# Optimization experiments

Hardware: AMD Instinct MI355X
Metric: run time of the kernel (lower is better)

The kernel has to match this reference:

```python
"""Hybrid decoder trunk: DEPTH layers of a single pre-RMSNorm mixer sub-layer with two
parallel token-mixer branches merged Griffin-style by per-channel sigmoid gates.

Branch A: chunked gMLP spatial gating (chunks of 128, masked lower-triangular 128x128
position-mixing matrix per channel group), Mamba-style SiLU gate path.
Branch B: LongNet-style dilated causal attention with patterns (128,1),(512,4),(2048,16),
keys gathered by stride, per-pattern outputs combined by softmax denominators, ALiBi
distance penalty, Mamba-style SiLU gate path.

Inputs: x (BATCH, SEQ, D_MODEL) plus stacked per-layer parameters.
Output: (BATCH, SEQ, D_MODEL).
"""
import jax, jax.numpy as jnp
from jax import lax

D_MODEL = 1024
BATCH = 8
SEQ = 2048
DEPTH = 4

CHUNK = 128
A_WIDTH = D_MODEL
A_GROUPS = 8
A_GROUP_DIM = A_WIDTH // A_GROUPS
N_HEADS = 16
HEAD_DIM = 64
B_WIDTH = N_HEADS * HEAD_DIM
DILATED_PATTERNS = ((128, 1), (512, 4), (2048, 16))
BLOCK = 128
N_BRANCHES = 2
EPS = 1e-6
NEG_INF = -1e30
IN_COLS = 3 * A_WIDTH + 4 * B_WIDTH + N_BRANCHES * D_MODEL


def rmsnorm(x, g):
    xf = x.astype(jnp.float32)
    y = xf * lax.rsqrt(jnp.mean(xf * xf, axis=-1, keepdims=True) + EPS)
    return (y * g.astype(jnp.float32)).astype(x.dtype)


def chunked_spatial_gating(u, v, w_s, b_s, g_v):
    """u, v: (B, S, A_WIDTH); w_s: (A_GROUPS, CHUNK, CHUNK); b_s: (A_GROUPS, CHUNK)."""
    Bn, S, _ = v.shape
    v = rmsnorm(v, g_v)
    vc = v.reshape(Bn, S // CHUNK, CHUNK, A_GROUPS, A_GROUP_DIM)
    causal = jnp.tril(jnp.ones((CHUNK, CHUNK), dtype=bool))
    w = jnp.where(causal[None], w_s, 0).astype(v.dtype)
    mixed = jnp.einsum('gts,bcsgd->bctgd', w, vc) + b_s.T[None, None, :, :, None]
    return u * mixed.reshape(Bn, S, A_WIDTH)


def dilated_pattern(q, k, v, slopes, window, dilation):
    """Causal dilated window attention. q,k,v: (B, H, S, Dh) float32.
    Query t attends to keys t - j*dilation, j = 0..window//dilation.
    Returns normalised output (B,H,S,Dh), row max (B,H,S), denominator (B,H,S)."""
    Bn, H, S, Dh = q.shape
    L = S // dilation
    nback = window // dilation
    nb = -(-L // BLOCK)
    pad = nb * BLOCK - L

    def to_blocks(t):
        t = t.reshape(Bn, H, L, dilation, Dh).transpose(0, 1, 3, 2, 4)
        t = jnp.pad(t, ((0, 0), (0, 0), (0, 0), (0, pad), (0, 0)))
        return t.reshape(Bn, H, dilation, nb, BLOCK, Dh)

    qb, kb, vb = to_blocks(q), to_blocks(k), to_blocks(v)

    def with_prev(t):
        prev = jnp.pad(t, ((0, 0), (0, 0), (0, 0), (1, 0), (0, 0), (0, 0)))[:, :, :, :-1]
        return jnp.concatenate([prev, t], axis=4)

    kw, vw = with_prev(kb), with_prev(vb)
    qpos = jnp.arange(BLOCK)[:, None] + BLOCK
    kpos = jnp.arange(2 * BLOCK)[None, :]
    dist = qpos - kpos
    key_idx = (jnp.arange(nb)[:, None, None] - 1) * BLOCK + kpos[None]
    valid = (dist >= 0) & (dist <= nback) & (key_idx >= 0)

    s = jnp.einsum('bhrnqd,bhrnkd->bhrnqk', qb, kw) * (Dh ** -0.5)
    s = s - slopes[None, :, None, None, None, None] * (dist * dilation).astype(jnp.float32)
    s = jnp.where(valid[None, None, None], s, NEG_INF)
    m = jnp.max(s, axis=-1)
    p = jnp.exp(s - m[..., None])
    l = jnp.sum(p, axis=-1)
    o = jnp.einsum('bhrnqk,bhrnkd->bhrnqd', p, vw) / l[..., None]

    def from_blocks(t):
        t = t.reshape(Bn, H, dilation, nb * BLOCK, *t.shape[5:])[:, :, :, :L]
        t = jnp.moveaxis(t, 2, 3)
        return t.reshape(Bn, H, S, *t.shape[4:])

    return from_blocks(o), from_blocks(m), from_blocks(l)


def dilated_attention(q, k, v):
    """q, k, v: (B, S, B_WIDTH) -> (B, S, B_WIDTH). Mixture of dilations weighted by
    softmax denominators (LongNet), with ALiBi penalties on token distance."""
    Bn, S, _ = q.shape
    heads = lambda t: t.astype(jnp.float32).reshape(Bn, S, N_HEADS, HEAD_DIM).transpose(0, 2, 1, 3)
    qh, kh, vh = heads(q), heads(k), heads(v)
    slopes = 2.0 ** (-8.0 * jnp.arange(1, N_HEADS + 1, dtype=jnp.float32) / N_HEADS)
    outs = [dilated_pattern(qh, kh, vh, slopes, w, d) for (w, d) in DILATED_PATTERNS]
    m_all = jnp.max(jnp.stack([m for (_, m, _) in outs]), axis=0)
    alphas = [l * jnp.exp(m - m_all) for (_, m, l) in outs]
    num = sum(a[..., None] * o for a, (o, _, _) in zip(alphas, outs))
    o = num / sum(alphas)[..., None]
    return o.transpose(0, 2, 1, 3).reshape(Bn, S, B_WIDTH).astype(q.dtype)


def setup_inputs(seed: int = 0) -> dict:
    key = jax.random.key(seed)
    ks = jax.random.split(key, 10)
    f32 = jnp.float32
    x = jax.random.normal(ks[0], (BATCH, SEQ, D_MODEL), f32)
    g_norm = 1.0 + 0.05 * jax.random.normal(ks[1], (DEPTH, D_MODEL), f32)
    w_in = jax.random.normal(ks[2], (DEPTH, D_MODEL, IN_COLS), f32) * D_MODEL ** -0.5
    w_s = jax.random.normal(ks[3], (DEPTH, A_GROUPS, CHUNK, CHUNK), f32) * CHUNK ** -0.5
    b_s = 1.0 + 0.1 * jax.random.normal(ks[4], (DEPTH, A_GROUPS, CHUNK), f32)
    g_v = 1.0 + 0.05 * jax.random.normal(ks[5], (DEPTH, A_WIDTH), f32)
    w_proj_a = jax.random.normal(ks[6], (DEPTH, A_WIDTH, D_MODEL), f32) * A_WIDTH ** -0.5
    w_proj_b = jax.random.normal(ks[7], (DEPTH, B_WIDTH, D_MODEL), f32) * B_WIDTH ** -0.5
    w_out = jax.random.normal(ks[8], (DEPTH, D_MODEL, D_MODEL), f32) * D_MODEL ** -0.5
    g_final = 1.0 + 0.05 * jax.random.normal(ks[9], (D_MODEL,), f32)
    return {"x": x, "g_norm": g_norm, "w_in": w_in, "w_s": w_s, "b_s": b_s, "g_v": g_v,
            "w_proj_a": w_proj_a, "w_proj_b": w_proj_b, "w_out": w_out, "g_final": g_final}


def reference(x, g_norm, w_in, w_s, b_s, g_v, w_proj_a, w_proj_b, w_out, g_final):
    splits = [A_WIDTH, 2 * A_WIDTH, 3 * A_WIDTH,
              3 * A_WIDTH + B_WIDTH, 3 * A_WIDTH + 2 * B_WIDTH,
              3 * A_WIDTH + 3 * B_WIDTH, 3 * A_WIDTH + 4 * B_WIDTH]
    for layer in range(DEPTH):
        h = rmsnorm(x, g_norm[layer])
        proj = h @ w_in[layer]
        a_u, a_v, a_gate, q, k, v, b_gate, gate_logits = jnp.split(proj, splits, axis=-1)
        y_a = chunked_spatial_gating(jax.nn.gelu(a_u), jax.nn.gelu(a_v),
                                     w_s[layer], b_s[layer], g_v[layer]) * jax.nn.silu(a_gate)
        y_b = dilated_attention(q, k, v) * jax.nn.silu(b_gate)
        g_a, g_b = jnp.split(jax.nn.sigmoid(gate_logits), N_BRANCHES, axis=-1)
        merged = g_a * (y_a @ w_proj_a[layer]) + g_b * (y_b @ w_proj_b[layer])
        x = x + merged @ w_out[layer]
    return rmsnorm(x, g_final)
```

## Files before the change

### kernel.hip

```cpp
#include <hip/hip_runtime.h>
#include <hip/hip_cooperative_groups.h>
#include <cstdio>
#include <cstdint>
namespace cg = cooperative_groups;
#ifndef DUP
#define DUP 0
#endif
#ifndef MK_MULTI
#define MK_MULTI 0
#endif
namespace pg8 {
#define PG8_LAS __attribute__((address_space(3)))
typedef unsigned short bf16_t;
typedef short bf16x8 __attribute__((ext_vector_type(8)));
typedef float f32x4 __attribute__((ext_vector_type(4)));
typedef unsigned u32x4 __attribute__((ext_vector_type(4)));
constexpr int BM = 256, BK = 64, HALF = 128, HTB = HALF * BK * 2  , STAGE_BYTES = 8 * HTB, NXCD = 8, WGM = 8;

__host__ __device__ __forceinline__ int lds_byte(int r, int c) { const int st = (r >> 4) * 2 + (c >> 5), rr = r & 15, cc = c & 31, ob = rr * 64 + cc * 2; return st * 1024 + (ob ^ (((ob >> 9) & 1) << 5)); }
__host__ __device__ __forceinline__ void stage_rc(int b, int& R, int& C) { const int st = b / 1024, sb = b % 1024, swz = sb ^ (((sb >> 9) & 1) << 5); R = (st >> 1) * 16 + swz / 64; C = (st & 1) * 32 + (swz % 64) / 2; }
__host__ __device__ __forceinline__ int perm32(int rho) { const int n = rho >> 4, i = rho & 15; return 8 * (i >> 2) + 4 * n + (i & 3); }

struct Unit { int pm, pn; };
struct Gemm { const bf16_t* A; const bf16_t* Bt; int M, N, K; };

struct StaticOrder {
    int nM, nN, nwg, G, c;
    __host__ __device__ void init(int M, int N, int G_, int c_) { nM = M / BM; nN = N / BM; nwg = nM * nN; G = G_; c = c_; }
    __host__ __device__ bool next(int i, Unit& u) const {
        const long L = (long)i * G + c; if (L >= nwg) return false;
        int wgid = (int)L; { const int q = nwg / NXCD, r = nwg % NXCD, xcd = wgid % NXCD, off = wgid / NXCD; wgid = (xcd < r ? xcd * (q + 1) : r * (q + 1) + (xcd - r) * q) + off; }
        const int nig = WGM * nN, gid = wgid / nig, fm = gid * WGM, gsz = (nM - fm) < WGM ? (nM - fm) : WGM;
        u.pm = fm + ((wgid % nig) % gsz); u.pn = (wgid % nig) / gsz; return true;
    }
    __device__ __forceinline__ void a_ready(const Unit&) const {}
    __device__ __forceinline__ void done(const Unit&) const {}
};
__device__ __forceinline__ unsigned cvt_pk_bf16(float lo, float hi) { unsigned r; asm volatile("v_cvt_pk_bf16_f32 %0, %1, %2" : "=v"(r) : "v"(lo), "v"(hi)); return r; }
template <class Epi, class Sched, bool ALIGN_EPI = false, bool SP2 = false>
__device__ __forceinline__ void gemm_phase(PG8_LAS unsigned char* lds, const Gemm g, const Sched& S, const Epi& E) {
    int tid = threadIdx.x; asm volatile("" : "+v"(tid));
    const int wid = __builtin_amdgcn_readfirstlane(tid >> 6), lane = tid & 63, wr = wid >> 2, wc = wid & 3, fr = lane & 15, fq = lane >> 4;
    const int K = g.K, nt = K / BK;
    unsigned voffA[2], voffB[2];
#pragma unroll
    for (int i = 0; i < 2; ++i) { int R, C; stage_rc(tid * 16 + i * 8192, R, C); const int Rb = Epi::PERM ? ((R & ~31) + perm32(R & 31)) : R;
        voffA[i] = (unsigned)(R * K + C) * 2u; voffB[i] = (unsigned)(Rb * K + C) * 2u; }
    const size_t kstep = (size_t)(BK * 2);
    const size_t hstep = (size_t)HALF * K * 2;
    const size_t tstep = 2 * hstep;
    const unsigned ldsw = (unsigned)wid * 1024u;
    const int aoff = lds_byte(wr * 64 + fr, fq * 8), boff = lds_byte(wc * 32 + fr, fq * 8);
#define PG8_SA(b, h) (((b) * 2 + (h)) * HTB)
#define PG8_SB(b, h) ((4 + (b) * 2 + (h)) * HTB)
#define PG8_STAGE(bufoff, gbase, voff) do { _Pragma("unroll") for (int _i = 0; _i < 2; ++_i) \
        __builtin_amdgcn_global_load_lds((const unsigned*)((const char*)(gbase) + (voff)[_i]), (PG8_LAS unsigned*)(lds + (bufoff) + ldsw + _i * 8192), 16, 0, 0); } while (0)
#define PG8_LDA(dst, b, h) do { _Pragma("unroll") for (int m = 0; m < 4; ++m) _Pragma("unroll") for (int k = 0; k < 2; ++k) dst[m][k] = *(const PG8_LAS bf16x8*)(lds + PG8_SA(b, h) + aoff + m * 2048 + k * 1024); } while (0)
#define PG8_LDB(dst, b, h) do { _Pragma("unroll") for (int n = 0; n < 2; ++n) _Pragma("unroll") for (int k = 0; k < 2; ++k) dst[n][k] = *(const PG8_LAS bf16x8*)(lds + PG8_SB(b, h) + boff + n * 2048 + k * 1024); } while (0)
#define PG8_MMA(ai, bj, At, Bt) do { __builtin_amdgcn_s_setprio(1); _Pragma("unroll") for (int m = 0; m < 4; ++m) _Pragma("unroll") for (int n = 0; n < 2; ++n) _Pragma("unroll") for (int k = 0; k < 2; ++k) \
        acc[ai][bj][m][n] = __builtin_amdgcn_mfma_f32_16x16x32_bf16(Bt[n][k], At[m][k], acc[ai][bj][m][n], 0, 0, 0); __builtin_amdgcn_s_setprio(0); } while (0)
#define PG8_WAIT_V(n) asm volatile("s_waitcnt vmcnt(" #n ")" ::: "memory")
#define PG8_WAIT_L(n) asm volatile("s_waitcnt lgkmcnt(" #n ")" ::: "memory")
#define PG8_BAR __builtin_amdgcn_s_barrier()
#define PG8_SCHED __builtin_amdgcn_sched_barrier(0)
    Unit cur, nxt; int ui = 0;
    if (!S.next(0, cur)) return;
    f32x4 acc[2][2][4][2];
#pragma unroll
    for (int a = 0; a < 2; ++a)
#pragma unroll
        for (int b = 0; b < 2; ++b)
#pragma unroll
            for (int m = 0; m < 4; ++m)
#pragma unroll
                for (int n = 0; n < 2; ++n) acc[a][b][m][n] = (f32x4){0.f, 0.f, 0.f, 0.f};
    bf16x8 At[4][2], B0[2][2], B1[2][2];
    const char* cA = (const char*)g.A + (size_t)cur.pm * tstep; const char* cB = (const char*)g.Bt + (size_t)cur.pn * tstep;
    S.a_ready(cur);
    if constexpr (SP2) {
        PG8_STAGE(PG8_SB(0, 0), cB, voffB); PG8_STAGE(PG8_SB(0, 1), cB + hstep, voffB); PG8_STAGE(PG8_SA(0, 0), cA, voffA); PG8_STAGE(PG8_SA(0, 1), cA + hstep, voffA);
        if (wr == 1) PG8_BAR;
        PG8_WAIT_V(2); PG8_BAR;
        PG8_STAGE(PG8_SB(1, 0), cB + kstep, voffB); PG8_STAGE(PG8_SA(1, 0), cA + kstep, voffA); PG8_STAGE(PG8_SB(1, 1), cB + hstep + kstep, voffB);
        PG8_WAIT_V(6); PG8_BAR;
    } else {
        PG8_STAGE(PG8_SB(0, 0), cB, voffB); PG8_STAGE(PG8_SA(0, 0), cA, voffA); PG8_STAGE(PG8_SB(0, 1), cB + hstep, voffB); PG8_STAGE(PG8_SA(0, 1), cA + hstep, voffA);
        if (wr == 1) PG8_BAR;
        PG8_WAIT_V(4); PG8_BAR;
        PG8_STAGE(PG8_SB(1, 0), cB + kstep, voffB); PG8_STAGE(PG8_SA(1, 0), cA + kstep, voffA); PG8_STAGE(PG8_SB(1, 1), cB + hstep + kstep, voffB);
        PG8_WAIT_V(6); PG8_BAR;
    }
    for (;;) {
        const bool has_next = S.next(ui + 1, nxt);
        const char* nA = has_next ? (const char*)g.A + (size_t)nxt.pm * tstep : cA; const char* nB = has_next ? (const char*)g.Bt + (size_t)nxt.pn * tstep : cB;
        for (int t = 0; t < nt; t += 2) {
            if constexpr (Epi::MIDK) { if (t == nt / 2) E.mid(acc, cur, wr, wc, fr, fq); }
            const bool last = (t == nt - 2);
            const char* a1 = cA + (size_t)(t + 1) * kstep;
            const char* a2 = last ? nA : cA + (size_t)(t + 2) * kstep; const char* b2 = last ? nB : cB + (size_t)(t + 2) * kstep;
            const char* a3 = a2 + kstep; const char* b3 = b2 + kstep;
            if (last && has_next) S.a_ready(nxt);
            if constexpr (SP2) {
            PG8_LDB(B0, 0, 0); PG8_LDB(B1, 0, 1); PG8_SCHED; PG8_LDA(At, 0, 0); PG8_STAGE(PG8_SA(1, 1), a1 + hstep, voffA);
            PG8_WAIT_V(8); PG8_WAIT_L(0); PG8_BAR; PG8_MMA(0, 0, At, B0); PG8_MMA(0, 1, At, B1); PG8_BAR; PG8_SCHED;
            PG8_LDA(At, 0, 1); PG8_STAGE(PG8_SB(0, 0), b2, voffB); PG8_STAGE(PG8_SB(0, 1), b2 + hstep, voffB); PG8_STAGE(PG8_SA(0, 0), a2, voffA);
            PG8_WAIT_V(8); PG8_WAIT_L(0); PG8_BAR; PG8_MMA(1, 0, At, B0); PG8_MMA(1, 1, At, B1); PG8_BAR; PG8_SCHED;
            PG8_LDB(B0, 1, 0); PG8_LDB(B1, 1, 1); PG8_SCHED; PG8_LDA(At, 1, 0); PG8_STAGE(PG8_SA(0, 1), a2 + hstep, voffA);
            PG8_WAIT_V(8); PG8_WAIT_L(0); PG8_BAR; PG8_MMA(0, 0, At, B0); PG8_MMA(0, 1, At, B1); PG8_BAR; PG8_SCHED;
            PG8_LDA(At, 1, 1); PG8_STAGE(PG8_SB(1, 0), b3, voffB); PG8_STAGE(PG8_SB(1, 1), b3 + hstep, voffB); PG8_STAGE(PG8_SA(1, 0), a3, voffA);
            PG8_WAIT_V(8); PG8_WAIT_L(0); PG8_BAR; PG8_MMA(1, 0, At, B0); PG8_MMA(1, 1, At, B1); PG8_BAR; PG8_SCHED;
            } else {
            PG8_LDB(B0, 0, 0); PG8_SCHED; PG8_LDA(At, 0, 0); PG8_STAGE(PG8_SA(1, 1), a1 + hstep, voffA);
            PG8_WAIT_L(8); PG8_BAR; PG8_WAIT_L(0); PG8_MMA(0, 0, At, B0); PG8_BAR; PG8_SCHED;
            PG8_LDB(B1, 0, 1); PG8_STAGE(PG8_SB(0, 0), b2, voffB);
            PG8_BAR; PG8_WAIT_L(0); PG8_MMA(0, 1, At, B1); PG8_BAR;
            PG8_LDA(At, 0, 1); PG8_STAGE(PG8_SA(0, 0), a2, voffA);
            PG8_BAR; PG8_WAIT_L(0); PG8_MMA(1, 0, At, B0); PG8_BAR; PG8_SCHED;
            PG8_STAGE(PG8_SB(0, 1), b2 + hstep, voffB);
            PG8_WAIT_V(6); PG8_BAR; PG8_MMA(1, 1, At, B1); PG8_BAR;
            PG8_LDB(B0, 1, 0); PG8_SCHED; PG8_LDA(At, 1, 0); PG8_STAGE(PG8_SA(0, 1), a2 + hstep, voffA);
            PG8_WAIT_L(8); PG8_BAR; PG8_WAIT_L(0); PG8_MMA(0, 0, At, B0); PG8_BAR; PG8_SCHED;
            PG8_LDB(B1, 1, 1); PG8_STAGE(PG8_SB(1, 0), b3, voffB);
            PG8_BAR; PG8_WAIT_L(0); PG8_MMA(0, 1, At, B1); PG8_BAR;
            PG8_LDA(At, 1, 1); PG8_STAGE(PG8_SA(1, 0), a3, voffA);
            PG8_BAR; PG8_WAIT_L(0); PG8_MMA(1, 0, At, B0); PG8_BAR; PG8_SCHED;
            PG8_STAGE(PG8_SB(1, 1), b3 + hstep, voffB);
            PG8_WAIT_V(6); PG8_BAR; PG8_MMA(1, 1, At, B1); PG8_BAR;
            }
        }
        if constexpr (ALIGN_EPI) { if (wr == 0) PG8_BAR; }
        if constexpr (!Epi::AFTER_DRAIN) { E(acc, cur, wr, wc, fr, fq); S.done(cur); }
        if (!has_next) break;
#pragma unroll
        for (int a = 0; a < 2; ++a)
#pragma unroll
            for (int b = 0; b < 2; ++b)
#pragma unroll
                for (int m = 0; m < 4; ++m)
#pragma unroll
                    for (int n = 0; n < 2; ++n) acc[a][b][m][n] = (f32x4){0.f, 0.f, 0.f, 0.f};
        cur = nxt; cA = nA; cB = nB; ++ui;
        if constexpr (ALIGN_EPI) { if (wr == 1) PG8_BAR; }
    }
    PG8_WAIT_V(0);
    if constexpr (!ALIGN_EPI) { if (wr == 0) PG8_BAR; }
    PG8_BAR;
    if constexpr (Epi::AFTER_DRAIN) { E.fused(acc, cur, wr, wc, fr, fq, lds, wid, lane); S.done(cur); }
#undef PG8_SA
#undef PG8_SB
#undef PG8_STAGE
#undef PG8_LDA
#undef PG8_LDB
#undef PG8_MMA
#undef PG8_WAIT_V
#undef PG8_WAIT_L
#undef PG8_BAR
#undef PG8_SCHED
}
}
using pg8::bf16_t; using pg8::bf16x8; using pg8::f32x4; using pg8::u32x4;
typedef unsigned u32x2 __attribute__((ext_vector_type(2)));
constexpr int NWAVES = 8;
constexpr int M_TOK = 16384, DM = 1024, SEQ = 2048, DEPTH = 4, IN_COLS = 9216;
constexpr int N_MAIN = 7168, N_SW = 2048;
constexpr float EPS = 1e-6f;
constexpr float LOG2E = 1.4426950408889634f;
constexpr float QSCALE = 0.125f * LOG2E;
constexpr size_t MiB = 1u << 20;
constexpr size_t WS_XSQ = 0;
constexpr size_t WS_VSQ = 512 * 1024;
constexpr size_t WS_BAR = 768 * 1024;
constexpr size_t WS_WM = 1 * MiB;
constexpr size_t WS_WT_MAIN = 2 * MiB;
constexpr size_t WS_WT_SW = 58 * MiB;
constexpr size_t WS_WT_A = 74 * MiB, WS_WT_B = 82 * MiB, WS_WT_O = 90 * MiB;
constexpr size_t WS_XB = 98 * MiB, WS_XBP = 130 * MiB;
constexpr size_t WS_ACT = 162 * MiB;
constexpr size_t ACT_STRIDE = (size_t)M_TOK * DM;
constexpr int P_T = M_TOK + 64;
constexpr int P_K = DM + 64;
constexpr size_t WS_GVT = 386 * MiB, WS_VT = 419 * MiB;
constexpr size_t WS_T = 452 * MiB;
constexpr size_t WS_MG = 516 * MiB;
constexpr size_t WS_END = 550 * MiB;
constexpr int RING_BYTES = 131072, LDS_BYTES = 147456;

#define GAS __attribute__((address_space(1)))
#define LAS __attribute__((address_space(3)))

__device__ __forceinline__ float bf2f(unsigned short h) { return __builtin_bit_cast(float, (unsigned)h << 16); }
__device__ __forceinline__ float bflo(unsigned w) { return __builtin_bit_cast(float, w << 16); }
__device__ __forceinline__ float bfhi(unsigned w) { return __builtin_bit_cast(float, w & 0xffff0000u); }
__device__ __forceinline__ unsigned pkbf(float lo, float hi) { return pg8::cvt_pk_bf16(lo, hi); }
__device__ __forceinline__ float sigm(float z) { return __builtin_amdgcn_rcpf(1.f + __builtin_amdgcn_exp2f(-LOG2E * z)); }
__device__ __forceinline__ float gelu_t(float v) { const float z = 1.5957691216057308f * v * (1.f + 0.044715f * v * v); return v * sigm(z); }
__device__ __forceinline__ float rs_of(float ss) { return __builtin_amdgcn_rsqf(ss * (1.0f / 1024.0f) + EPS); }
__device__ __forceinline__ int pi_row(int row) { return (row & ~2047) | ((row & 3) << 9) | ((row & 2047) >> 2); }
__device__ __forceinline__ int pi_inv(int p) { return (p & ~2047) | ((p & 511) << 2) | ((p >> 9) & 3); }

__device__ __forceinline__ size_t cm_off(int p, int chan) { return ((size_t)((((p >> 11) * 4 + ((p >> 9) & 3)) * 16 + ((p >> 5) & 15)) * 1024 + chan)) * 32 + (p & 31); }
__device__ __forceinline__ size_t kb_off(int row, int col) { const int b = row >> 11, tl = row & 2047; return (size_t)(((((b * 16 + (col >> 6)) * 4 + (tl & 3)) * 16 + (tl >> 7)) * 32 + ((tl >> 2) & 31))) * 64 + (col & 63); }
// ... 60 lines not shown
#pragma unroll
            for (int bj = 0; bj < 2; ++bj)
#pragma unroll
                for (int e = 0; e < 8; ++e) { float s = ss[bj][e];
                    s += __shfl_xor(s, 1); s += __shfl_xor(s, 2); s += __shfl_xor(s, 4); s += __shfl_xor(s, 8);
                    if (fr == bj * 8 + e) mine = s; }
            atomicAdd(vsq + colbase + (fr >> 3) * 128 + (fr & 7), mine);
        }
    }
};
struct EpiMerge2 {
    static constexpr bool PERM = true, AFTER_DRAIN = false, MIDK = true;
    const bf16_t* GA; const bf16_t* GB; bf16_t* MG;
    __device__ __forceinline__ void mid(f32x4 (&acc)[2][2][4][2], const pg8::Unit& u, int wr, int wc, int fr, int fq) const {
        asm volatile("" : "+v"(fr), "+v"(fq));
        const int col0 = u.pn * 256 + wc * 32 + 8 * fq, row0 = u.pm * 256 + wr * 64 + fr;
#pragma unroll
        for (int ai = 0; ai < 2; ++ai)
#pragma unroll
            for (int m = 0; m < 4; ++m)
#pragma unroll
                for (int bj = 0; bj < 2; ++bj) { const size_t off = (size_t)(row0 + ai * 128 + m * 16) * DM + col0 + bj * 128;
                    const u32x4 ga = *(const u32x4*)(GA + off), gb = *(const u32x4*)(GB + off);
                    f32x4 r0, r1;
                    r0[0] = bflo(ga.x) * __builtin_amdgcn_rcpf(bflo(gb.x)); r0[1] = bfhi(ga.x) * __builtin_amdgcn_rcpf(bfhi(gb.x)); r0[2] = bflo(ga.y) * __builtin_amdgcn_rcpf(bflo(gb.y)); r0[3] = bfhi(ga.y) * __builtin_amdgcn_rcpf(bfhi(gb.y));
                    r1[0] = bflo(ga.z) * __builtin_amdgcn_rcpf(bflo(gb.z)); r1[1] = bfhi(ga.z) * __builtin_amdgcn_rcpf(bfhi(gb.z)); r1[2] = bflo(ga.w) * __builtin_amdgcn_rcpf(bflo(gb.w)); r1[3] = bfhi(ga.w) * __builtin_amdgcn_rcpf(bfhi(gb.w));
                    acc[ai][bj][m][0] = acc[ai][bj][m][0] * r0; acc[ai][bj][m][1] = acc[ai][bj][m][1] * r1; }
    }
    __device__ __forceinline__ void operator()(const f32x4 (&acc)[2][2][4][2], const pg8::Unit& u, int wr, int wc, int fr, int fq) const {
        asm volatile("" : "+v"(fr), "+v"(fq));
        const int col0 = u.pn * 256 + wc * 32 + 8 * fq, row0 = u.pm * 256 + wr * 64 + fr;
#pragma unroll
        for (int ai = 0; ai < 2; ++ai)
#pragma unroll
            for (int m = 0; m < 4; ++m)
#pragma unroll
                for (int bj = 0; bj < 2; ++bj) { const size_t off = (size_t)(row0 + ai * 128 + m * 16) * DM + col0 + bj * 128;
                    const u32x4 g = *(const u32x4*)(GB + off);
                    f32x4 a, b; a[0] = bflo(g.x); a[1] = bfhi(g.x); a[2] = bflo(g.y); a[3] = bfhi(g.y); b[0] = bflo(g.z); b[1] = bfhi(g.z); b[2] = bflo(g.w); b[3] = bfhi(g.w);
                    const f32x4 r0 = a * acc[ai][bj][m][0], r1 = b * acc[ai][bj][m][1];
                    u32x4 w; w.x = pkbf(r0[0], r0[1]); w.y = pkbf(r0[2], r0[3]); w.z = pkbf(r1[0], r1[1]); w.w = pkbf(r1[2], r1[3]);
                    *(u32x4*)(MG + off) = w; }
    }
};
struct EpiOut {
    static constexpr bool PERM = true, AFTER_DRAIN = false, MIDK = false;
    const float* xin; float* xout; bf16_t* xb; bf16_t* xbp; float* xsq_next;
    __device__ __forceinline__ void operator()(const f32x4 (&acc)[2][2][4][2], const pg8::Unit& u, int wr, int wc, int fr, int fq) const {
        asm volatile("" : "+v"(fr), "+v"(fq));
        const int col0 = u.pn * 256 + wc * 32 + 8 * fq, row0 = u.pm * 256 + wr * 64 + fr;
#pragma unroll
        for (int ai = 0; ai < 2; ++ai)
#pragma unroll
            for (int m = 0; m < 4; ++m) { const int row = row0 + ai * 128 + m * 16, prow = pi_row(row); float ss = 0.f;
#pragma unroll
                for (int bj = 0; bj < 2; ++bj) { const size_t off = (size_t)row * DM + col0 + bj * 128;
                    const f32x4 r0 = *(const f32x4*)(xin + off) + acc[ai][bj][m][0], r1 = *(const f32x4*)(xin + off + 4) + acc[ai][bj][m][1];
                    *(f32x4*)(xout + off) = r0; *(f32x4*)(xout + off + 4) = r1;
                    ss += (r0[0] * r0[0] + r0[1] * r0[1]) + (r0[2] * r0[2] + r0[3] * r0[3]) + (r1[0] * r1[0] + r1[1] * r1[1]) + (r1[2] * r1[2] + r1[3] * r1[3]);
                    u32x4 w; w.x = pkbf(r0[0], r0[1]); w.y = pkbf(r0[2], r0[3]); w.z = pkbf(r1[0], r1[1]); w.w = pkbf(r1[2], r1[3]);
                    *(u32x4*)(xb + off) = w; *(u32x4*)(xbp + (size_t)prow * DM + col0 + bj * 128) = w; }
                ss += __shfl_xor(ss, 16); ss += __shfl_xor(ss, 32);
                if (fq == 0) atomicAdd(xsq_next + row, ss); }
    }
};
struct MixP { const bf16_t* WM; const bf16_t* GVT; const bf16_t* VT; const bf16_t* K; bf16_t* U; bf16_t* Q; const bf16_t* AG; const bf16_t* BG; const float* vsq; const float* b_s; const float* g_v; bf16_t* UO; bf16_t* QO; };
#define MFMA16(a, b, c) __builtin_amdgcn_mfma_f32_16x16x32_bf16((a), (b), (c), 0, 0, 0)

__device__ __forceinline__ void gating_stage(const MixP& p, int itw, LAS unsigned char* buf, int wave, int lane) {
    const int g = itw & 7, c = (itw >> 3) & 15, b = itw >> 7, r16 = lane >> 2, pp = lane & 3;
#pragma unroll
    for (int q = 0; q < 4; ++q) { const int chunk = wave * 4 + q, dt = chunk >> 2, ks = chunk & 3;
        const bf16_t* src = p.GVT + ((size_t)(((b * 4 + ks) * 16 + c) * 1024 + g * 128 + 16 * dt + r16)) * 32 + 8 * (pp ^ ((r16 >> 2) & 3));
        __builtin_amdgcn_global_load_lds((const unsigned*)src, (LAS unsigned*)(buf + chunk * 1024), 16, 0, 0); }
}
__device__ __forceinline__ void gating_item(const MixP& p, int layer, int it, int lane, const LAS unsigned char* tile, LAS unsigned char* io) {
    const int tt = it & 7, g = (it >> 3) & 7, c = (it >> 6) & 15, b = it >> 10;
    const int j = lane & 15, kg = lane >> 4;
    const bf16_t* wm = p.WM + ((size_t)((layer * 8 + g) * 128 + 16 * tt + j)) * 128 + 8 * kg;
    const size_t tok0 = (size_t)b * 2048 + 128 * c + 16 * tt;
    { const int rr = lane >> 4, pos = lane & 15;
#pragma unroll
      for (int q = 0; q < 4; ++q) { const int row = 4 * q + rr; const size_t off = (tok0 + row) * DM + g * 128 + 8 * (pos ^ row);
          __builtin_amdgcn_global_load_lds((const unsigned*)(p.U + off), (LAS unsigned*)(io + q * 1024), 16, 0, 0);
          __builtin_amdgcn_global_load_lds((const unsigned*)(p.AG + off), (LAS unsigned*)(io + 4096 + q * 1024), 16, 0, 0); } }
    const int t = 16 * tt + j;
    const float bias = p.b_s[(layer * 8 + g) * 128 + t];
    f32x4 acc[8];
#pragma unroll
    for (int dt = 0; dt < 8; ++dt) acc[dt] = (f32x4){0.f, 0.f, 0.f, 0.f};
    bf16x8 bfr[4];
#pragma unroll
    for (int ks = 0; ks < 4; ++ks) {
        const int pb = b * 2048 + ks * 512 + 32 * c + 8 * kg;
        const u32x4 wraw = *(const u32x4*)(wm + 32 * ks);
        const f32x4 q0 = *(const f32x4*)(p.vsq + pb), q1 = *(const f32x4*)(p.vsq + pb + 4);
        u32x4 bw;
        bw.x = pkbf(bflo(wraw.x) * rs_of(q0[0]), bfhi(wraw.x) * rs_of(q0[1])); bw.y = pkbf(bflo(wraw.y) * rs_of(q0[2]), bfhi(wraw.y) * rs_of(q0[3]));
        bw.z = pkbf(bflo(wraw.z) * rs_of(q1[0]), bfhi(wraw.z) * rs_of(q1[1])); bw.w = pkbf(bflo(wraw.w) * rs_of(q1[2]), bfhi(wraw.w) * rs_of(q1[3]));
        bfr[ks] = __builtin_bit_cast(bf16x8, bw);
    }
#pragma unroll
    for (int ks = 0; ks < 4; ++ks) {
#pragma unroll
        for (int dt = 0; dt < 8; ++dt) { const bf16x8 afr = *(const LAS bf16x8*)(tile + (dt * 4 + ks) * 1024 + (j * 4 + (kg ^ ((j >> 2) & 3))) * 16); acc[dt] = MFMA16(afr, bfr[ks], acc[dt]); }
    }
    asm volatile("s_waitcnt vmcnt(0)" ::: "memory");
#pragma unroll
    for (int dt = 0; dt < 8; ++dt) { const int d4 = g * 128 + 16 * dt + 4 * kg; LAS unsigned char* cell = io + j * 256 + (((2 * dt + (kg >> 1)) ^ j) & 15) * 16 + (kg & 1) * 8;
        const f32x4 gv = *(const f32x4*)(p.g_v + layer * 1024 + d4);
        const u32x2 u2 = *(const LAS u32x2*)cell, a2 = *(const LAS u32x2*)(cell + 4096);
        const float g0 = bflo(a2.x), g1 = bfhi(a2.x), g2 = bflo(a2.y), g3 = bfhi(a2.y);
        const float y0 = gelu_t(bflo(u2.x)) * (acc[dt][0] * gv[0] + bias) * (g0 * sigm(g0)), y1 = gelu_t(bfhi(u2.x)) * (acc[dt][1] * gv[1] + bias) * (g1 * sigm(g1));
        const float y2 = gelu_t(bflo(u2.y)) * (acc[dt][2] * gv[2] + bias) * (g2 * sigm(g2)), y3 = gelu_t(bfhi(u2.y)) * (acc[dt][3] * gv[3] + bias) * (g3 * sigm(g3));
// ... 279 lines not shown
struct Args { const float* in[10]; float* out; unsigned char* ws; int ph_lo, ph_hi; };
constexpr int N_PHASES = 2 + 4 * DEPTH;

__global__ void __launch_bounds__(NWAVES * 64, 2) hyb_fwd(Args args) {
    extern __shared__ __attribute__((aligned(16))) unsigned char lds[];
    LAS unsigned char* L = (LAS unsigned char*)lds;
    const int tid = threadIdx.x, wave = __builtin_amdgcn_readfirstlane(tid >> 6);
#define lane lane_id()
    const int G = gridDim.x, bx = blockIdx.x, vcu = (G % 8 == 0) ? (bx % 8) * (G / 8) + bx / 8 : bx;
    const int gw = vcu * NWAVES + wave, NGW = G * NWAVES;
    const float* x_in = args.in[0]; const float* g_norm = args.in[1]; const float* w_in = args.in[2]; const float* w_s = args.in[3]; const float* b_s = args.in[4];
    const float* g_v = args.in[5]; const float* w_pa = args.in[6]; const float* w_pb = args.in[7]; const float* w_out = args.in[8]; const float* g_final = args.in[9];
#define WS_PTRS() unsigned char* ws = args.ws; asm volatile("" : "+s"(ws)); \
    float* xsq = (float*)(ws + WS_XSQ); float* vsq = (float*)(ws + WS_VSQ); \
    bf16_t* WM = (bf16_t*)(ws + WS_WM); bf16_t* WTM = (bf16_t*)(ws + WS_WT_MAIN); bf16_t* WTS = (bf16_t*)(ws + WS_WT_SW); \
    bf16_t* WTA = (bf16_t*)(ws + WS_WT_A); bf16_t* WTB = (bf16_t*)(ws + WS_WT_B); bf16_t* WTO = (bf16_t*)(ws + WS_WT_O); \
    bf16_t* XB = (bf16_t*)(ws + WS_XB); bf16_t* XBP = (bf16_t*)(ws + WS_XBP); bf16_t* ACT = (bf16_t*)(ws + WS_ACT); \
    bf16_t* GVT = (bf16_t*)(ws + WS_GVT); bf16_t* VT = (bf16_t*)(ws + WS_VT); float* T = (float*)(ws + WS_T); bf16_t* MG = (bf16_t*)(ws + WS_MG); \
    bf16_t* bU = ACT; bf16_t* bAG = ACT + ACT_STRIDE; bf16_t* bQ = ACT + 2 * ACT_STRIDE; bf16_t* bK = ACT + 3 * ACT_STRIDE; bf16_t* bBG = ACT + 4 * ACT_STRIDE; \
    bf16_t* bGA = ACT + 5 * ACT_STRIDE; bf16_t* bGB = ACT + 6 * ACT_STRIDE; \
    (void)xsq; (void)vsq; (void)WM; (void)WTM; (void)WTS; (void)WTA; (void)WTB; (void)WTO; (void)XB; (void)XBP; (void)GVT; (void)VT; (void)T; (void)MG; \
    (void)bU; (void)bAG; (void)bQ; (void)bK; (void)bBG; (void)bGA; (void)bGB
    const int lo = args.ph_lo, hi = args.ph_hi;
#define IN(k) (lo <= (k) && (k) < hi)
#define SEAM(k) do { if (IN(k) && IN((k) + 1)) { xcd_barrier(xbar); } } while (0)

    if (IN(0)) {
        WS_PTRS();
        const int lane0 = lane_id();
        LAS float* scr = (LAS float*)(L + wave * 16384);
        constexpr int T_IN = 16 * 288, T_SQ = 16 * 32, NT = DEPTH * (T_IN + 3 * T_SQ);
#define tile_desc(it) tr_desc((it), w_in, g_norm, w_pa, w_pb, w_out, WTM, WTS, WTA, WTO)
        { TrRegs ra, rb;
          if (gw < NT) tr_load(ra, tile_desc(gw), lane0);
          for (int it = gw; it < NT; it += 2 * NGW) {
              const int it1 = it + NGW, it2 = it + 2 * NGW;
              if (it1 < NT) tr_load(rb, tile_desc(it1), lane0);
              tr_store(ra, tile_desc(it), scr, lane0);
              if (it2 < NT) tr_load(ra, tile_desc(it2), lane0);
              if (it1 < NT) tr_store(rb, tile_desc(it1), scr, lane0);
          } }
#undef tile_desc
        for (int m0 = gw; m0 < M_TOK; m0 += 4 * NGW) {
            f32x4 v[4][4];
#pragma unroll
            for (int rr = 0; rr < 4; ++rr) { const int mrow = m0 + rr * NGW; if (mrow < M_TOK) { const f32x4* xr = (const f32x4*)(x_in + (size_t)mrow * DM) + lane0;
#pragma unroll
                for (int q = 0; q < 4; ++q) v[rr][q] = xr[64 * q]; } }
#pragma unroll
            for (int rr = 0; rr < 4; ++rr) { const int mrow = m0 + rr * NGW; if (mrow < M_TOK) { float s = 0.f;
#pragma unroll
                for (int q = 0; q < 4; ++q) s += (v[rr][q][0] * v[rr][q][0] + v[rr][q][1] * v[rr][q][1]) + (v[rr][q][2] * v[rr][q][2] + v[rr][q][3] * v[rr][q][3]);
                s = wave_sum(s);
                u32x2* o1 = (u32x2*)(XB + (size_t)mrow * DM) + lane0; u32x2* o2 = (u32x2*)(XBP + (size_t)pi_row(mrow) * DM) + lane0;
#pragma unroll
                for (int q = 0; q < 4; ++q) { u32x2 w; w.x = pkbf(v[rr][q][0], v[rr][q][1]); w.y = pkbf(v[rr][q][2], v[rr][q][3]); o1[64 * q] = w; o2[64 * q] = w; }
                if (lane0 == 0) xsq[mrow] = s; } }
        }
        const int gt = vcu * (NWAVES * 64) + tid, NGT = G * NWAVES * 64;
        for (int i = gt; i < 4 * M_TOK; i += NGT) { xsq[M_TOK + i] = 0.f; vsq[i] = 0.f; }
        for (int i = gt; i < XCD_BAR_WORDS; i += NGT) ((unsigned*)(ws + WS_BAR))[i] = 0u;
        for (int i = gt; i < DEPTH * 8 * 128 * 128; i += NGT) { const int sg = i & 127, t = (i >> 7) & 127, s = (sg & 31) * 4 + (sg >> 5);
            const float v = (s <= t) ? w_s[(size_t)(i >> 14) * 16384 + t * 128 + s] : 0.f; WM[i] = (bf16_t)(pkbf(v, 0.f) & 0xffffu); }
    }
    XcdBarrier xbar; xbar.bar = (unsigned*)(args.ws + WS_BAR); xbar.x = 0; xbar.st = (volatile LAS unsigned*)(L + RING_BYTES + 64);
    if (tid < 2) xbar.st[tid] = 0u;
    if (IN(0) && IN(1)) { __threadfence(); cg::this_grid().sync(); }
    if (hi - lo > 1) xbar = xcd_barrier_post((unsigned*)(args.ws + WS_BAR), (volatile LAS unsigned*)(L + RING_BYTES + 64));

    for (int layer = 0; layer < DEPTH; ++layer) {
        const int ph = 1 + 4 * layer;
        if (IN(ph)) {
            WS_PTRS();
            { pg8::Gemm g{XB, WTM + (size_t)layer * N_MAIN * DM, M_TOK, N_MAIN, DM}; pg8::StaticOrder S; S.init(M_TOK, N_MAIN, G, bx);
              EpiMain E{ACT, xsq + layer * M_TOK, MG};
              pg8::gemm_phase<EpiMain, pg8::StaticOrder, true, true>(L, g, S, E);
              if (DUP & 1) pg8::gemm_phase<EpiMain, pg8::StaticOrder, true, true>(L, g, S, E); }
            { pg8::Gemm g{WTS + (size_t)layer * N_SW * DM, XBP, N_SW, M_TOK, DM}; pg8::StaticOrder S; S.init(N_SW, M_TOK, G, bx);
              EpiSw E{GVT, VT, xsq + layer * M_TOK, vsq + layer * M_TOK};
              pg8::gemm_phase<EpiSw, pg8::StaticOrder, true, true>(L, g, S, E); }
        }
        SEAM(ph);
        if (IN(ph + 1)) {
            WS_PTRS(); int ln = lane; asm volatile("" : "+v"(ln));
            MixP p{WM, GVT, VT, (const bf16_t*)MG, bU, bQ, bAG, bBG, vsq + layer * M_TOK, b_s, g_v, (bf16_t*)T, (bf16_t*)T + 1024};
            { int k = 0;
              if (vcu < 1024) gating_stage(p, vcu, L, wave, ln);
              for (int itw = vcu; itw < 1024; itw += G, ++k) {
                  asm volatile("s_waitcnt vmcnt(0)" ::: "memory"); __syncthreads();
                  if (itw + G < 1024) gating_stage(p, itw + G, L + ((k + 1) & 1) * 32768, wave, ln);
                  gating_item(p, layer, itw * 8 + wave, ln, L + (k & 1) * 32768, L + 65536 + wave * 8192);
              }
              __syncthreads(); }
            LAS float* tbl = (LAS float*)(L + RING_BYTES + 1024);
            int vid = vcu;
            if (hi - lo > 1) {
                if (threadIdx.x == 0) { unsigned pre = 0u;
                    for (unsigned jx = 0; jx < 16; ++jx) { const unsigned cx = xb_ld(&xbar.bar[XB_XCNT(jx)]); if (jx < xbar.x) pre += cx; }
                    xbar.st[3] = pre + xbar.st[2]; }
                __syncthreads(); vid = (int)xbar.st[3]; }
            for (int v = vid; v < 256; v += G) {
                const int h = v >> 4, q = (v & 15) * 8 + wave, rho = q & 3, nbsel = (q >> 2) & 15;
                __syncthreads(); build_bias_table(tbl, h, tid); __syncthreads();
                for (int r = 0; r < 4; ++r) {
                    if (DUP & 8) { MixP pd = p; pd.QO = MG; attn_item(pd, tbl, 2 * r + (q >> 6), h, (r & 1) ? 15 - nbsel : nbsel, rho, ln); }
                    attn_item(p, tbl, 2 * r + (q >> 6), h, (r & 1) ? 15 - nbsel : nbsel, rho, ln); }
            }
            __syncthreads();
        }
        SEAM(ph + 1);
        if (IN(ph + 2)) {
            WS_PTRS();
            pg8::Gemm g{(const bf16_t*)T, WTA + (size_t)layer * DM * 2048, M_TOK, DM, 2048}; pg8::StaticOrder S; S.init(M_TOK, DM, G, bx);
            EpiMerge2 E{bGA, bGB, MG}; pg8::gemm_phase<EpiMerge2, pg8::StaticOrder, true, true>(L, g, S, E);
        }
        SEAM(ph + 2);
        if (IN(ph + 3)) {
            WS_PTRS();
            pg8::Gemm g{MG, WTO + (size_t)layer * DM * DM, M_TOK, DM, DM}; pg8::StaticOrder S; S.init(M_TOK, DM, G, bx);
            EpiOut E{layer == 0 ? x_in : args.out, args.out, XB, XBP, xsq + (layer + 1) * M_TOK};
            pg8::gemm_phase<EpiOut, pg8::StaticOrder, true, true>(L, g, S, E);
        }
        SEAM(ph + 3);
    }
    if (IN(N_PHASES - 1)) {
        WS_PTRS();
        const float* fs = xsq + DEPTH * M_TOK; const int lane1 = lane_id();
        f32x4 gq[4];
#pragma unroll
        for (int q = 0; q < 4; ++q) gq[q] = *((const f32x4*)g_final + lane1 + 64 * q);
        for (int m0 = gw; m0 < M_TOK; m0 += 4 * NGW) {
            f32x4 v[4][4]; float rs[4];
#pragma unroll
            for (int rr = 0; rr < 4; ++rr) { const int mrow = m0 + rr * NGW; if (mrow < M_TOK) { rs[rr] = fs[mrow]; const f32x4* xr = (const f32x4*)(args.out + (size_t)mrow * DM) + lane1;
#pragma unroll
                for (int q = 0; q < 4; ++q) v[rr][q] = xr[64 * q]; } }
#pragma unroll
            for (int rr = 0; rr < 4; ++rr) { const int mrow = m0 + rr * NGW; if (mrow < M_TOK) { const float r_ = rs_of(rs[rr]); f32x4* xr = (f32x4*)(args.out + (size_t)mrow * DM) + lane1;
#pragma unroll
                for (int q = 0; q < 4; ++q) xr[64 * q] = v[rr][q] * r_ * gq[q]; } }
        }
    }
#undef IN
#undef SEAM
#undef WS_PTRS
#undef lane
}


extern "C" void kernel_launch(void* const* d_in, const int* in_sizes, int n_in, void* d_out, int out_size, void* d_ws, size_t ws_size, hipStream_t stream) {
    static int grid = 0;
    if (grid == 0) {
        if (n_in != 10 || in_sizes[0] != M_TOK * DM || out_size != M_TOK * DM || ws_size < WS_END) { fprintf(stderr, "kernel_launch: unexpected shapes / workspace (%d inputs, ws %zu, need %zu)\n", n_in, ws_size, (size_t)WS_END); grid = -1; return; }
        int dev = 0, cus = 0, per_cu = 0;
        (void)hipGetDevice(&dev); (void)hipDeviceGetAttribute(&cus, hipDeviceAttributeMultiprocessorCount, dev);
        if (hipFuncSetAttribute((const void*)hyb_fwd, hipFuncAttributeMaxDynamicSharedMemorySize, LDS_BYTES) != hipSuccess) { fprintf(stderr, "kernel_launch: hipFuncSetAttribute failed\n"); grid = -1; return; }
        if (hipOccupancyMaxActiveBlocksPerMultiprocessor(&per_cu, (const void*)hyb_fwd, NWAVES * 64, LDS_BYTES) != hipSuccess || per_cu != 1) per_cu = 1;
        (void)hipGetLastError();
        if (cus <= 0) cus = 256;
        grid = cus * per_cu;
    }
    if (grid < 0) return;
    Args a{};
    for (int i = 0; i < 10; ++i) a.in[i] = (const float*)d_in[i];
    a.out = (float*)d_out; a.ws = (unsigned char*)d_ws;
#if MK_MULTI
    for (int ph = 0; ph < N_PHASES; ++ph) { a.ph_lo = ph; a.ph_hi = ph + 1; hipLaunchKernelGGL(hyb_fwd, dim3(grid), dim3(NWAVES * 64), LDS_BYTES, stream, a); }
#else
    a.ph_lo = 0; a.ph_hi = N_PHASES;
    void* kargs[] = {&a};
    hipError_t e = hipLaunchCooperativeKernel((const void*)hyb_fwd, dim3(grid), dim3(NWAVES * 64), kargs, LDS_BYTES, stream);
    if (e != hipSuccess) fprintf(stderr, "kernel_launch: cooperative launch failed: %s (grid %d)\n", hipGetErrorString(e), grid);
#endif
}
```

Measured before the change: 2.578 ms.

## Drop permuted XBP copy; gather B rows from XB via permuted addressing

The spatial-mixing GEMM previously read a separately written, row-permuted bf16 copy of the normalized residual (XBP). The GEMM loader now computes the permuted row addresses directly from the plain XB buffer via a strided base and row stride. This removes the second bf16 store in the out-projection epilogue and the pre-pass. The final RMSNorm loop is also simplified to a per-row loop without register batching. The B loads become strided across rows, which may reduce coalescing or L2 locality in that GEMM.

```diff
diff --git a/kernel.hip b/kernel.hip
--- a/kernel.hip
+++ b/kernel.hip
@@ -22,7 +22,7 @@
 __host__ __device__ __forceinline__ int perm32(int rho) { const int n = rho >> 4, i = rho & 15; return 8 * (i >> 2) + 4 * n + (i & 3); }
 
 struct Unit { int pm, pn; };
-struct Gemm { const bf16_t* A; const bf16_t* Bt; int M, N, K; };
+struct Gemm { const bf16_t* A; const bf16_t* Bt; int M, N, K; int bpi; };
 
 struct StaticOrder {
     int nM, nN, nwg, G, c;
@@ -42,13 +42,16 @@
     int tid = threadIdx.x; asm volatile("" : "+v"(tid));
     const int wid = __builtin_amdgcn_readfirstlane(tid >> 6), lane = tid & 63, wr = wid >> 2, wc = wid & 3, fr = lane & 15, fq = lane >> 4;
     const int K = g.K, nt = K / BK;
+    const int brs = g.bpi ? 4 : 1;
     unsigned voffA[2], voffB[2];
 #pragma unroll
     for (int i = 0; i < 2; ++i) { int R, C; stage_rc(tid * 16 + i * 8192, R, C); const int Rb = Epi::PERM ? ((R & ~31) + perm32(R & 31)) : R;
-        voffA[i] = (unsigned)(R * K + C) * 2u; voffB[i] = (unsigned)(Rb * K + C) * 2u; }
+        voffA[i] = (unsigned)(R * K + C) * 2u; voffB[i] = (unsigned)(Rb * brs * K + C) * 2u; }
     const size_t kstep = (size_t)(BK * 2);
     const size_t hstep = (size_t)HALF * K * 2;
     const size_t tstep = 2 * hstep;
+    const size_t hstepB = hstep * brs;
+#define PG8_BBASE(pn) ((const char*)g.Bt + (g.bpi ? (size_t)((((pn) * 256) & ~2047) | ((((pn) * 256) & 511) << 2) | ((((pn) * 256) >> 9) & 3)) * (size_t)(K * 2) : (size_t)(pn) * tstep))
     const unsigned ldsw = (unsigned)wid * 1024u;
     const int aoff = lds_byte(wr * 64 + fr, fq * 8), boff = lds_byte(wc * 32 + fr, fq * 8);
 #define PG8_SA(b, h) (((b) * 2 + (h)) * HTB)
@@ -75,24 +78,24 @@
 #pragma unroll
                 for (int n = 0; n < 2; ++n) acc[a][b][m][n] = (f32x4){0.f, 0.f, 0.f, 0.f};
     bf16x8 At[4][2], B0[2][2], B1[2][2];
-    const char* cA = (const char*)g.A + (size_t)cur.pm * tstep; const char* cB = (const char*)g.Bt + (size_t)cur.pn * tstep;
+    const char* cA = (const char*)g.A + (size_t)cur.pm * tstep; const char* cB = PG8_BBASE(cur.pn);
     S.a_ready(cur);
     if constexpr (SP2) {
-        PG8_STAGE(PG8_SB(0, 0), cB, voffB); PG8_STAGE(PG8_SB(0, 1), cB + hstep, voffB); PG8_STAGE(PG8_SA(0, 0), cA, voffA); PG8_STAGE(PG8_SA(0, 1), cA + hstep, voffA);
+        PG8_STAGE(PG8_SB(0, 0), cB, voffB); PG8_STAGE(PG8_SB(0, 1), cB + hstepB, voffB); PG8_STAGE(PG8_SA(0, 0), cA, voffA); PG8_STAGE(PG8_SA(0, 1), cA + hstep, voffA);
         if (wr == 1) PG8_BAR;
         PG8_WAIT_V(2); PG8_BAR;
-        PG8_STAGE(PG8_SB(1, 0), cB + kstep, voffB); PG8_STAGE(PG8_SA(1, 0), cA + kstep, voffA); PG8_STAGE(PG8_SB(1, 1), cB + hstep + kstep, voffB);
+        PG8_STAGE(PG8_SB(1, 0), cB + kstep, voffB); PG8_STAGE(PG8_SA(1, 0), cA + kstep, voffA); PG8_STAGE(PG8_SB(1, 1), cB + hstepB + kstep, voffB);
         PG8_WAIT_V(6); PG8_BAR;
     } else {
-        PG8_STAGE(PG8_SB(0, 0), cB, voffB); PG8_STAGE(PG8_SA(0, 0), cA, voffA); PG8_STAGE(PG8_SB(0, 1), cB + hstep, voffB); PG8_STAGE(PG8_SA(0, 1), cA + hstep, voffA);
+        PG8_STAGE(PG8_SB(0, 0), cB, voffB); PG8_STAGE(PG8_SA(0, 0), cA, voffA); PG8_STAGE(PG8_SB(0, 1), cB + hstepB, voffB); PG8_STAGE(PG8_SA(0, 1), cA + hstep, voffA);
         if (wr == 1) PG8_BAR;
         PG8_WAIT_V(4); PG8_BAR;
-        PG8_STAGE(PG8_SB(1, 0), cB + kstep, voffB); PG8_STAGE(PG8_SA(1, 0), cA + kstep, voffA); PG8_STAGE(PG8_SB(1, 1), cB + hstep + kstep, voffB);
+        PG8_STAGE(PG8_SB(1, 0), cB + kstep, voffB); PG8_STAGE(PG8_SA(1, 0), cA + kstep, voffA); PG8_STAGE(PG8_SB(1, 1), cB + hstepB + kstep, voffB);
         PG8_WAIT_V(6); PG8_BAR;
     }
     for (;;) {
         const bool has_next = S.next(ui + 1, nxt);
-        const char* nA = has_next ? (const char*)g.A + (size_t)nxt.pm * tstep : cA; const char* nB = has_next ? (const char*)g.Bt + (size_t)nxt.pn * tstep : cB;
+        const char* nA = has_next ? (const char*)g.A + (size_t)nxt.pm * tstep : cA; const char* nB = has_next ? PG8_BBASE(nxt.pn) : cB;
         for (int t = 0; t < nt; t += 2) {
             if constexpr (Epi::MIDK) { if (t == nt / 2) E.mid(acc, cur, wr, wc, fr, fq); }
             const bool last = (t == nt - 2);
@@ -103,11 +106,11 @@
             if constexpr (SP2) {
             PG8_LDB(B0, 0, 0); PG8_LDB(B1, 0, 1); PG8_SCHED; PG8_LDA(At, 0, 0); PG8_STAGE(PG8_SA(1, 1), a1 + hstep, voffA);
             PG8_WAIT_V(8); PG8_WAIT_L(0); PG8_BAR; PG8_MMA(0, 0, At, B0); PG8_MMA(0, 1, At, B1); PG8_BAR; PG8_SCHED;
-            PG8_LDA(At, 0, 1); PG8_STAGE(PG8_SB(0, 0), b2, voffB); PG8_STAGE(PG8_SB(0, 1), b2 + hstep, voffB); PG8_STAGE(PG8_SA(0, 0), a2, voffA);
+            PG8_LDA(At, 0, 1); PG8_STAGE(PG8_SB(0, 0), b2, voffB); PG8_STAGE(PG8_SB(0, 1), b2 + hstepB, voffB); PG8_STAGE(PG8_SA(0, 0), a2, voffA);
             PG8_WAIT_V(8); PG8_WAIT_L(0); PG8_BAR; PG8_MMA(1, 0, At, B0); PG8_MMA(1, 1, At, B1); PG8_BAR; PG8_SCHED;
             PG8_LDB(B0, 1, 0); PG8_LDB(B1, 1, 1); PG8_SCHED; PG8_LDA(At, 1, 0); PG8_STAGE(PG8_SA(0, 1), a2 + hstep, voffA);
             PG8_WAIT_V(8); PG8_WAIT_L(0); PG8_BAR; PG8_MMA(0, 0, At, B0); PG8_MMA(0, 1, At, B1); PG8_BAR; PG8_SCHED;
-            PG8_LDA(At, 1, 1); PG8_STAGE(PG8_SB(1, 0), b3, voffB); PG8_STAGE(PG8_SB(1, 1), b3 + hstep, voffB); PG8_STAGE(PG8_SA(1, 0), a3, voffA);
+            PG8_LDA(At, 1, 1); PG8_STAGE(PG8_SB(1, 0), b3, voffB); PG8_STAGE(PG8_SB(1, 1), b3 + hstepB, voffB); PG8_STAGE(PG8_SA(1, 0), a3, voffA);
             PG8_WAIT_V(8); PG8_WAIT_L(0); PG8_BAR; PG8_MMA(1, 0, At, B0); PG8_MMA(1, 1, At, B1); PG8_BAR; PG8_SCHED;
             } else {
             PG8_LDB(B0, 0, 0); PG8_SCHED; PG8_LDA(At, 0, 0); PG8_STAGE(PG8_SA(1, 1), a1 + hstep, voffA);
@@ -116,7 +119,7 @@
             PG8_BAR; PG8_WAIT_L(0); PG8_MMA(0, 1, At, B1); PG8_BAR;
             PG8_LDA(At, 0, 1); PG8_STAGE(PG8_SA(0, 0), a2, voffA);
             PG8_BAR; PG8_WAIT_L(0); PG8_MMA(1, 0, At, B0); PG8_BAR; PG8_SCHED;
-            PG8_STAGE(PG8_SB(0, 1), b2 + hstep, voffB);
+            PG8_STAGE(PG8_SB(0, 1), b2 + hstepB, voffB);
             PG8_WAIT_V(6); PG8_BAR; PG8_MMA(1, 1, At, B1); PG8_BAR;
             PG8_LDB(B0, 1, 0); PG8_SCHED; PG8_LDA(At, 1, 0); PG8_STAGE(PG8_SA(0, 1), a2 + hstep, voffA);
             PG8_WAIT_L(8); PG8_BAR; PG8_WAIT_L(0); PG8_MMA(0, 0, At, B0); PG8_BAR; PG8_SCHED;
@@ -124,7 +127,7 @@
             PG8_BAR; PG8_WAIT_L(0); PG8_MMA(0, 1, At, B1); PG8_BAR;
             PG8_LDA(At, 1, 1); PG8_STAGE(PG8_SA(1, 0), a3, voffA);
             PG8_BAR; PG8_WAIT_L(0); PG8_MMA(1, 0, At, B0); PG8_BAR; PG8_SCHED;
-            PG8_STAGE(PG8_SB(1, 1), b3 + hstep, voffB);
+            PG8_STAGE(PG8_SB(1, 1), b3 + hstepB, voffB);
             PG8_WAIT_V(6); PG8_BAR; PG8_MMA(1, 1, At, B1); PG8_BAR;
             }
         }
@@ -147,6 +150,7 @@
     PG8_BAR;
     if constexpr (Epi::AFTER_DRAIN) { E.fused(acc, cur, wr, wc, fr, fq, lds, wid, lane); S.done(cur); }
 #undef PG8_SA
+#undef PG8_BBASE
 #undef PG8_SB
 #undef PG8_STAGE
 #undef PG8_LDA
@@ -313,14 +317,14 @@
 #pragma unroll
         for (int ai = 0; ai < 2; ++ai)
 #pragma unroll
-            for (int m = 0; m < 4; ++m) { const int row = row0 + ai * 128 + m * 16, prow = pi_row(row); float ss = 0.f;
+            for (int m = 0; m < 4; ++m) { const int row = row0 + ai * 128 + m * 16; float ss = 0.f;
 #pragma unroll
                 for (int bj = 0; bj < 2; ++bj) { const size_t off = (size_t)row * DM + col0 + bj * 128;
                     const f32x4 r0 = *(const f32x4*)(xin + off) + acc[ai][bj][m][0], r1 = *(const f32x4*)(xin + off + 4) + acc[ai][bj][m][1];
                     *(f32x4*)(xout + off) = r0; *(f32x4*)(xout + off + 4) = r1;
                     ss += (r0[0] * r0[0] + r0[1] * r0[1]) + (r0[2] * r0[2] + r0[3] * r0[3]) + (r1[0] * r1[0] + r1[1] * r1[1]) + (r1[2] * r1[2] + r1[3] * r1[3]);
                     u32x4 w; w.x = pkbf(r0[0], r0[1]); w.y = pkbf(r0[2], r0[3]); w.z = pkbf(r1[0], r1[1]); w.w = pkbf(r1[2], r1[3]);
-                    *(u32x4*)(xb + off) = w; *(u32x4*)(xbp + (size_t)prow * DM + col0 + bj * 128) = w; }
+                    *(u32x4*)(xb + off) = w; }
                 ss += __shfl_xor(ss, 16); ss += __shfl_xor(ss, 32);
                 if (fq == 0) atomicAdd(xsq_next + row, ss); }
     }
@@ -706,9 +710,9 @@
 #pragma unroll
                 for (int q = 0; q < 4; ++q) s += (v[rr][q][0] * v[rr][q][0] + v[rr][q][1] * v[rr][q][1]) + (v[rr][q][2] * v[rr][q][2] + v[rr][q][3] * v[rr][q][3]);
                 s = wave_sum(s);
-                u32x2* o1 = (u32x2*)(XB + (size_t)mrow * DM) + lane0; u32x2* o2 = (u32x2*)(XBP + (size_t)pi_row(mrow) * DM) + lane0;
-#pragma unroll
-                for (int q = 0; q < 4; ++q) { u32x2 w; w.x = pkbf(v[rr][q][0], v[rr][q][1]); w.y = pkbf(v[rr][q][2], v[rr][q][3]); o1[64 * q] = w; o2[64 * q] = w; }
+                u32x2* o1 = (u32x2*)(XB + (size_t)mrow * DM) + lane0;
+#pragma unroll
+                for (int q = 0; q < 4; ++q) { u32x2 w; w.x = pkbf(v[rr][q][0], v[rr][q][1]); w.y = pkbf(v[rr][q][2], v[rr][q][3]); o1[64 * q] = w; }
                 if (lane0 == 0) xsq[mrow] = s; } }
         }
         const int gt = vcu * (NWAVES * 64) + tid, NGT = G * NWAVES * 64;
@@ -730,7 +734,7 @@
               EpiMain E{ACT, xsq + layer * M_TOK, MG};
               pg8::gemm_phase<EpiMain, pg8::StaticOrder, true, true>(L, g, S, E);
               if (DUP & 1) pg8::gemm_phase<EpiMain, pg8::StaticOrder, true, true>(L, g, S, E); }
-            { pg8::Gemm g{WTS + (size_t)layer * N_SW * DM, XBP, N_SW, M_TOK, DM}; pg8::StaticOrder S; S.init(N_SW, M_TOK, G, bx);
+            { pg8::Gemm g{WTS + (size_t)layer * N_SW * DM, XB, N_SW, M_TOK, DM, 1};     pg8::StaticOrder S; S.init(N_SW, M_TOK, G, bx);
               EpiSw E{GVT, VT, xsq + layer * M_TOK, vsq + layer * M_TOK};
               pg8::gemm_phase<EpiSw, pg8::StaticOrder, true, true>(L, g, S, E); }
         }
@@ -780,20 +784,9 @@
     if (IN(N_PHASES - 1)) {
         WS_PTRS();
         const float* fs = xsq + DEPTH * M_TOK; const int lane1 = lane_id();
-        f32x4 gq[4];
-#pragma unroll
-        for (int q = 0; q < 4; ++q) gq[q] = *((const f32x4*)g_final + lane1 + 64 * q);
-        for (int m0 = gw; m0 < M_TOK; m0 += 4 * NGW) {
-            f32x4 v[4][4]; float rs[4];
-#pragma unroll
-            for (int rr = 0; rr < 4; ++rr) { const int mrow = m0 + rr * NGW; if (mrow < M_TOK) { rs[rr] = fs[mrow]; const f32x4* xr = (const f32x4*)(args.out + (size_t)mrow * DM) + lane1;
-#pragma unroll
-                for (int q = 0; q < 4; ++q) v[rr][q] = xr[64 * q]; } }
-#pragma unroll
-            for (int rr = 0; rr < 4; ++rr) { const int mrow = m0 + rr * NGW; if (mrow < M_TOK) { const float r_ = rs_of(rs[rr]); f32x4* xr = (f32x4*)(args.out + (size_t)mrow * DM) + lane1;
-#pragma unroll
-                for (int q = 0; q < 4; ++q) xr[64 * q] = v[rr][q] * r_ * gq[q]; } }
-        }
+        for (int mrow = gw; mrow < M_TOK; mrow += NGW) { const float rs = rs_of(fs[mrow]); f32x4* xr = (f32x4*)(args.out + (size_t)mrow * DM) + lane1;
+#pragma unroll
+            for (int q = 0; q < 4; ++q) { const f32x4 gq = *((const f32x4*)g_final + lane1 + 64 * q); xr[64 * q] = xr[64 * q] * rs * gq; } }
     }
 #undef IN
 #undef SEAM
```

Result: faster. 2.475 ms (-4.0%).
